# Kernel tuning notes

Hardware: AMD Instinct MI355X
Metric: run time of the kernel (lower is better)

## Reference

```python
"""Hybrid decoder layer with parallel head groups (Hymba-style integration).

Inputs: x (BATCH, SEQ, D_MODEL) float32 plus per-layer parameters stacked on a
leading DEPTH axis. 16 learned meta tokens are prepended, so the trunk runs
on L = SEQ + 16 positions. Each layer does:
  h = x + W_out [ DiffAttn(group A) || ConformerConv(group B) ](RMSNorm(x))
  h = h + W_down relu(W_up RMSNorm(h))^2
The meta tokens are dropped at the end. Output: (BATCH, SEQ, D_MODEL).
"""
import math
import jax, jax.numpy as jnp
from jax import lax

D_MODEL = 1024
BATCH = 4
SEQ = 8192
DEPTH = 1

N_META = 16
D_MIX = D_MODEL
D_ATTN = D_MIX // 2
D_CONV = D_MIX - D_ATTN
ATTN_HEADS = 4
HEAD_DIM = D_ATTN // (2 * ATTN_HEADS)
V_HEAD_DIM = 2 * HEAD_DIM
ROPE_DIM = HEAD_DIM // 4
ROPE_THETA = 500000.0
CONV_WIDTH = 31
D_FF = 4 * D_MODEL
Q_BLOCK = 128
EPS = 1e-6
N_Q_COLS = ATTN_HEADS * 2 * HEAD_DIM
N_K_COLS = ATTN_HEADS * 2 * HEAD_DIM
N_V_COLS = ATTN_HEADS * V_HEAD_DIM
N_C_COLS = 2 * D_CONV
D_IN = N_Q_COLS + N_K_COLS + N_V_COLS + N_C_COLS


def rms_norm(x, g):
    xf = x.astype(jnp.float32)
    y = xf * lax.rsqrt(jnp.mean(xf * xf, axis=-1, keepdims=True) + EPS)
    return (y * g.astype(jnp.float32)).astype(x.dtype)


def layer_norm(x, g, b):
    xf = x.astype(jnp.float32)
    mu = jnp.mean(xf, axis=-1, keepdims=True)
    var = jnp.mean(jnp.square(xf - mu), axis=-1, keepdims=True)
    y = (xf - mu) * lax.rsqrt(var + EPS)
    return (y * g.astype(jnp.float32) + b.astype(jnp.float32)).astype(x.dtype)


def lambda_init(layer_idx):
    return 0.8 - 0.6 * math.exp(-0.3 * layer_idx)


def rope_tables(length):
    inv_freq = ROPE_THETA ** (-jnp.arange(0, ROPE_DIM, 2, dtype=jnp.float32) / ROPE_DIM)
    ang = jnp.arange(length, dtype=jnp.float32)[:, None] * inv_freq[None, :]
    return jnp.cos(ang), jnp.sin(ang)


def apply_partial_rope(t, cos, sin):
    c = cos[None, :, None, None, :].astype(t.dtype)
    s = sin[None, :, None, None, :].astype(t.dtype)
    half = ROPE_DIM // 2
    x1 = t[..., :half]
    x2 = t[..., half:ROPE_DIM]
    rot = jnp.concatenate([x1 * c - x2 * s, x2 * c + x1 * s], axis=-1)
    return jnp.concatenate([rot, t[..., ROPE_DIM:]], axis=-1)


def diff_attention(q, k, v, q_gain, k_gain, lam_q1, lam_k1, lam_q2, lam_k2, subln_gain, lam_init):
    """Causal differential attention. q,k: (B, L, H*2*HEAD_DIM), v: (B, L, H*V_HEAD_DIM).
    Returns (B, L, H*V_HEAD_DIM)."""
    B, L, _ = q.shape
    n_blocks = -(-L // Q_BLOCK)
    Lp = n_blocks * Q_BLOCK
    q = q.reshape(B, L, ATTN_HEADS, 2, HEAD_DIM)
    k = k.reshape(B, L, ATTN_HEADS, 2, HEAD_DIM)
    v = v.reshape(B, L, ATTN_HEADS, V_HEAD_DIM)
    q = rms_norm(q, q_gain)
    k = rms_norm(k, k_gain)
    pad = Lp - L
    q = jnp.pad(q, ((0, 0), (0, pad), (0, 0), (0, 0), (0, 0)))
    k = jnp.pad(k, ((0, 0), (0, pad), (0, 0), (0, 0), (0, 0)))
    v32 = jnp.pad(v, ((0, 0), (0, pad), (0, 0), (0, 0))).astype(jnp.float32)
    cos, sin = rope_tables(Lp)
    q = apply_partial_rope(q, cos, sin)
    k = apply_partial_rope(k, cos, sin)
    lam = (jnp.exp(jnp.sum(lam_q1.astype(jnp.float32) * lam_k1.astype(jnp.float32)))
           - jnp.exp(jnp.sum(lam_q2.astype(jnp.float32) * lam_k2.astype(jnp.float32)))
           + lam_init)
    scale = HEAD_DIM ** -0.5
    key_pos = jnp.arange(Lp)

    def block(i):
        start = i * Q_BLOCK
        qb = lax.dynamic_slice_in_dim(q, start, Q_BLOCK, axis=1)
        s = jnp.einsum('bqhcd,bkhcd->bhcqk', qb, k).astype(jnp.float32) * scale
        q_pos = start + jnp.arange(Q_BLOCK)
        mask = key_pos[None, :] <= q_pos[:, None]
        s = jnp.where(mask[None, None, None], s, -jnp.inf)
        p = jax.nn.softmax(s, axis=-1)
        a = p[:, :, 0] - lam * p[:, :, 1]
        return jnp.einsum('bhqk,bkhe->bqhe', a, v32)

    o = lax.map(block, jnp.arange(n_blocks))
    o = jnp.transpose(o, (1, 0, 2, 3, 4)).reshape(B, Lp, ATTN_HEADS, V_HEAD_DIM)[:, :L]
    o = o.astype(v.dtype)
    o = rms_norm(o, subln_gain) * (1.0 - lam_init)
    return o.reshape(B, L, ATTN_HEADS * V_HEAD_DIM)


def conformer_conv(u, conv_w, conv_b, ln_g, ln_b):
    """u: (B, L, 2*D_CONV) pointwise-projected input. GLU -> causal depthwise conv ->
    LayerNorm over channels -> swish. Returns (B, L, D_CONV); the closing pointwise
    projection is the conv group's slice of the shared output projection."""
    a, g = jnp.split(u, 2, axis=-1)
    h = a * jax.nn.sigmoid(g)
    h = lax.conv_general_dilated(
        h, conv_w[:, None, :].astype(h.dtype), window_strides=(1,),
        padding=[(CONV_WIDTH - 1, 0)],
        dimension_numbers=('NWC', 'WIO', 'NWC'),
        feature_group_count=D_CONV) + conv_b.astype(h.dtype)
    h = layer_norm(h, ln_g, ln_b)
    return jax.nn.silu(h)


def setup_inputs(seed: int = 0) -> dict:
    key = jax.random.key(seed)
    ks = jax.random.split(key, 20)
    f = jnp.float32
    n = lambda k, shape, s: (jax.random.normal(k, shape, f) * s).astype(f)
    return {
        "x": n(ks[0], (BATCH, SEQ, D_MODEL), 1.0),
        "meta_tokens": n(ks[1], (N_META, D_MODEL), 1.0),
        "norm1_gain": 1.0 + n(ks[2], (DEPTH, D_MODEL), 0.02),
        "w_in": n(ks[3], (DEPTH, D_MODEL, D_IN), D_MODEL ** -0.5),
        "q_norm_gain": 1.0 + n(ks[4], (DEPTH, HEAD_DIM), 0.02),
        "k_norm_gain": 1.0 + n(ks[5], (DEPTH, HEAD_DIM), 0.02),
        "lambda_q1": n(ks[6], (DEPTH, HEAD_DIM), 0.1),
        "lambda_k1": n(ks[7], (DEPTH, HEAD_DIM), 0.1),
        "lambda_q2": n(ks[8], (DEPTH, HEAD_DIM), 0.1),
        "lambda_k2": n(ks[9], (DEPTH, HEAD_DIM), 0.1),
        "subln_gain": 1.0 + n(ks[10], (DEPTH, V_HEAD_DIM), 0.02),
        "conv_w": n(ks[11], (DEPTH, CONV_WIDTH, D_CONV), CONV_WIDTH ** -0.5),
        "conv_b": n(ks[12], (DEPTH, D_CONV), 0.02),
        "conv_ln_gain": 1.0 + n(ks[13], (DEPTH, D_CONV), 0.02),
        "conv_ln_bias": n(ks[14], (DEPTH, D_CONV), 0.02),
        "w_out": n(ks[15], (DEPTH, D_MIX, D_MODEL), D_MIX ** -0.5),
        "norm2_gain": 1.0 + n(ks[16], (DEPTH, D_MODEL), 0.02),
        "w_up": n(ks[17], (DEPTH, D_MODEL, D_FF), D_MODEL ** -0.5),
        "w_down": n(ks[18], (DEPTH, D_FF, D_MODEL), D_FF ** -0.5),
    }


def reference(x, meta_tokens, norm1_gain, w_in, q_norm_gain, k_norm_gain,
              lambda_q1, lambda_k1, lambda_q2, lambda_k2, subln_gain,
              conv_w, conv_b, conv_ln_gain, conv_ln_bias, w_out,
              norm2_gain, w_up, w_down):
    B = x.shape[0]
    meta = jnp.broadcast_to(meta_tokens[None].astype(x.dtype), (B, N_META, D_MODEL))
    h = jnp.concatenate([meta, x], axis=1)
    for l in range(DEPTH):
        hn = rms_norm(h, norm1_gain[l])
        proj = jnp.einsum('bld,de->ble', hn, w_in[l])
        q = proj[..., :N_Q_COLS]
        k = proj[..., N_Q_COLS:N_Q_COLS + N_K_COLS]
        v = proj[..., N_Q_COLS + N_K_COLS:N_Q_COLS + N_K_COLS + N_V_COLS]
        u = proj[..., N_Q_COLS + N_K_COLS + N_V_COLS:]
        attn_out = diff_attention(q, k, v, q_norm_gain[l], k_norm_gain[l],
                                  lambda_q1[l], lambda_k1[l], lambda_q2[l], lambda_k2[l],
                                  subln_gain[l], lambda_init(l))
        conv_out = conformer_conv(u, conv_w[l], conv_b[l],
                                  conv_ln_gain[l], conv_ln_bias[l])
        mixed = jnp.concatenate([attn_out, conv_out], axis=-1)
        h = h + jnp.einsum('ble,ed->bld', mixed, w_out[l])
        hn = rms_norm(h, norm2_gain[l])
        a = jax.nn.relu(jnp.einsum('bld,df->blf', hn, w_up[l]))
        h = h + jnp.einsum('blf,fd->bld', a * a, w_down[l])
    return h[:, N_META:]
```

## Files before the change

### kernel.hip

```cpp
#include <hip/hip_cooperative_groups.h>
#include <cmath>
#include <hip/hip_runtime.h>
#include <cstdio>
#include <cstdint>
namespace pg8 {
#define PG8_LAS __attribute__((address_space(3)))
typedef unsigned short bf16_t;
typedef short bf16x8 __attribute__((ext_vector_type(8)));
typedef float f32x4 __attribute__((ext_vector_type(4)));
typedef unsigned u32x4 __attribute__((ext_vector_type(4)));
constexpr int BM = 256, BK = 64, HALF = 128, HTB = HALF * BK * 2  , STAGE_BYTES = 8 * HTB, NXCD = 8, WGM = 8;

__host__ __device__ __forceinline__ int lds_byte(int r, int c) { const int st = (r >> 4) * 2 + (c >> 5), rr = r & 15, cc = c & 31, ob = rr * 64 + cc * 2; return st * 1024 + (ob ^ (((ob >> 9) & 1) << 5)); }
__host__ __device__ __forceinline__ void stage_rc(int b, int& R, int& C) { const int st = b / 1024, sb = b % 1024, swz = sb ^ (((sb >> 9) & 1) << 5); R = (st >> 1) * 16 + swz / 64; C = (st & 1) * 32 + (swz % 64) / 2; }
__host__ __device__ __forceinline__ int perm32(int rho) { const int n = rho >> 4, i = rho & 15; return 8 * (i >> 2) + 4 * n + (i & 3); }

struct Unit { int pm, pn; };
struct Gemm { const bf16_t* A; const bf16_t* Bt; int M, N, K; };

struct StaticOrder {
    int nM, nN, nwg, G, c;
    __host__ __device__ void init(int M, int N, int G_, int c_) { nM = M / BM; nN = N / BM; nwg = nM * nN; G = G_; c = c_; }
    __host__ __device__ bool next(int i, Unit& u) const {
        const long L = (long)i * G + c; if (L >= nwg) return false;
// ... 720 lines not shown
  if(hi==0)wsf[32+r32]=l_reg;asm volatile("s_waitcnt lgkmcnt(0)":::"memory");
  float rli[16];
  #pragma unroll
  for(int r=0;r<16;++r)rli[r]=__builtin_amdgcn_rcpf(wsf[32+crow(r,hi)]);
  { bf16*park=(bf16*)(shm+V2_LDS_OST)+wid*4096;
    if(MODE==0){
      #pragma unroll
      for(int r=0;r<16;++r){const int orow=crow(r,hi);
        #pragma unroll
        for(int d0=0;d0<4;++d0)park[orow*128+d0*32+r32]=__float2bfloat16(o[d0][r]*rli[r]);}
      asm volatile("s_waitcnt lgkmcnt(0)":::"memory");
    } else {
      #pragma unroll
      for(int r=0;r<16;++r){const int orow=crow(r,hi);
        #pragma unroll
        for(int d0=0;d0<4;++d0){const float o1=__bfloat162float(park[orow*128+d0*32+r32]); park[orow*128+d0*32+r32]=__float2bfloat16(o1-lam*(o[d0][r]*rli[r]));}}
      asm volatile("s_waitcnt lgkmcnt(0)":::"memory");
      bf16*Ow=Ou+(long)(wid*QBLK)*PO;
      const int ch=lane&15; const f32x4v g0=*(const f32x4v*)(subg+8*ch), g1=*(const f32x4v*)(subg+8*ch+4);
      #pragma unroll
      for(int i=0;i<8;++i){const int row=i*4+(lane>>4); const u32x4 v=*(const u32x4*)(park+row*128+ch*8);
        float d[8]; d[0]=__uint_as_float(v.x<<16);d[1]=__uint_as_float(v.x&0xffff0000u);d[2]=__uint_as_float(v.y<<16);d[3]=__uint_as_float(v.y&0xffff0000u);d[4]=__uint_as_float(v.z<<16);d[5]=__uint_as_float(v.z&0xffff0000u);d[6]=__uint_as_float(v.w<<16);d[7]=__uint_as_float(v.w&0xffff0000u);
        float ss=(d[0]*d[0]+d[1]*d[1])+(d[2]*d[2]+d[3]*d[3])+(d[4]*d[4]+d[5]*d[5])+(d[6]*d[6]+d[7]*d[7]);
        ss+=__shfl_xor(ss,1);ss+=__shfl_xor(ss,2);ss+=__shfl_xor(ss,4);ss+=__shfl_xor(ss,8);
        const float rs=__builtin_amdgcn_rsqf(ss*(1.0f/128.0f)+1e-6f)*oscale;
        u32x4 w; w.x=cvtpk_s(d[0]*rs*g0[0],d[1]*rs*g0[1]); w.y=cvtpk_s(d[2]*rs*g0[2],d[3]*rs*g0[3]); w.z=cvtpk_s(d[4]*rs*g1[0],d[5]*rs*g1[1]); w.w=cvtpk_s(d[6]*rs*g1[2],d[7]*rs*g1[3]);
        ATTN_STORE16(Ow+(long)row*PO+ch*8,w);}
      asm volatile("s_waitcnt lgkmcnt(0)":::"memory");
    } }
  asm volatile("s_waitcnt lgkmcnt(0)\n\ts_barrier":::"memory");
  #undef DMA_K
  #undef DMA_V
  #undef CMASK
  #undef ROT
}
#undef SBAR
#undef WAIT_BAR

}
namespace cg = cooperative_groups;
constexpr int NWAVES = 8;
constexpr int NB = 4, SEQ = 8192, DM = 1024, NMETA = 16, DIN = 2560, DFF = 4096, DCONV = 512, CONVW = 31;
constexpr int MX = NB * SEQ;
constexpr int MP = MX + 256;
constexpr int SPAD = pg8::SPAD;
constexpr float EPS = 1e-6f;
constexpr size_t MiB = 1u << 20;
constexpr size_t WS_CTL = 0, WS_WIN = 1 * MiB, WS_WOUT = 6 * MiB, WS_WUP = 8 * MiB, WS_WDN = 16 * MiB, WS_ROPE = 24 * MiB, WS_SSQ = 25 * MiB, WS_RN = 27 * MiB,
                 WS_H1B = 28 * MiB, WS_MIX = 92 * MiB, WS_HB = 156 * MiB, WS_XN = 156 * MiB, WS_O = 156 * MiB, WS_Q = 222 * MiB, WS_K = 254 * MiB, WS_V = 287 * MiB, WS_G = 320 * MiB,
                 WS_END = 412 * MiB;
static_assert(WS_XN + (size_t)MP * DM * 2 <= WS_Q && WS_K + (size_t)NB * SPAD * 512 * 2 <= WS_V && WS_G + (size_t)NB * SPAD * 512 * 2 <= WS_HB + (size_t)MX * DFF * 2 && WS_HB + (size_t)MX * DFF * 2 <= WS_END, "d_ws map");
constexpr int RING_BYTES = 131072, LDS_BYTES = 147456;

#define LAS __attribute__((address_space(3)))
typedef unsigned short bf16;
typedef unsigned v4u __attribute__((ext_vector_type(4)));
typedef float f32x4 __attribute__((ext_vector_type(4)));
typedef float f32x2 __attribute__((ext_vector_type(2)));
#define LDS_WAIT() asm volatile("s_waitcnt lgkmcnt(0)" ::: "memory")
__device__ __forceinline__ unsigned pk2(float lo, float hi) { return pg8::cvt_pk_bf16(lo, hi); }
__device__ __forceinline__ float bf_lo(unsigned u) { return __uint_as_float(u << 16); }
__device__ __forceinline__ float bf_hi(unsigned u) { return __uint_as_float(u & 0xffff0000u); }
__device__ __forceinline__ float wave_sum(float v) {
#pragma unroll
    for (int o = 1; o < 64; o <<= 1) v += __shfl_xor(v, o);
    return v;
}

#define XB_TMO      128
#define XB_XCNT(j)  (256  + 64 * (j))
#define XB_XSUB(j)  (1280 + 64 * (j))
#define XB_XGEN(j)  (2304 + 64 * (j))
#define XB_TOP      3328
#define XB_TOPGEN   3392
#define XCD_BAR_WORDS 3456
#define XB_SPIN_CAP (1u << 18)

__device__ __forceinline__ unsigned xb_ld(unsigned* p)              { return __hip_atomic_load(p, __ATOMIC_RELAXED, __HIP_MEMORY_SCOPE_AGENT); }
__device__ __forceinline__ unsigned xb_add(unsigned* p, unsigned v) { return __hip_atomic_fetch_add(p, v, __ATOMIC_RELAXED, __HIP_MEMORY_SCOPE_AGENT); }
__device__ __forceinline__ unsigned xb_xcc_id() { return (unsigned)__builtin_amdgcn_s_getreg((3 << 11) | 20) & 0xFu; }
#define XB_SPIN(cond, bar) do { unsigned _sp = 0; while (cond) { __builtin_amdgcn_s_sleep(1); \
    if ((++_sp & 255u) == 0u) { if (xb_ld(&(bar)[XB_TMO])) break; if (_sp > XB_SPIN_CAP) { atomicAdd(&(bar)[XB_TMO], 1u); break; } } } } while (0)

struct XcdBarrier {
    unsigned* bar; unsigned x;
    volatile LAS unsigned* st;
};

__device__ __forceinline__ XcdBarrier xcd_barrier_post(unsigned* bar, volatile LAS unsigned* st) {
    XcdBarrier b; b.bar = bar; b.x = xb_xcc_id(); b.st = st;
    if (threadIdx.x == 0) (void)xb_add(&bar[XB_XCNT(b.x)], 1u);
    return b;
}
__device__ __forceinline__ void xcd_barrier_complete(unsigned* bar, unsigned x, unsigned& nloc, unsigned& nx) {
    const unsigned G = gridDim.x * gridDim.y * gridDim.z;
    unsigned sum, cnt, mine, sp = 0u;
    for (;;) {
        sum = 0u; cnt = 0u; mine = 0u;
#pragma unroll
        for (unsigned j = 0; j < 16; ++j) { const unsigned c = xb_ld(&bar[XB_XCNT(j)]); sum += c; cnt += (c > 0u) ? 1u : 0u; mine = (j == x) ? c : mine; }
        if (sum == G) break;
        __builtin_amdgcn_s_sleep(1);
        if ((++sp & 255u) == 0u) { if (xb_ld(&bar[XB_TMO])) break; if (sp > XB_SPIN_CAP) { atomicAdd(&bar[XB_TMO], 1u); break; } }
    }
    nloc = mine > 0u ? mine : 1u; nx = cnt > 0u ? cnt : 1u;
}

__device__ __forceinline__ void xcd_barrier(const XcdBarrier& b) {
    asm volatile("s_waitcnt vmcnt(0)" ::: "memory");
    __syncthreads();
    if (threadIdx.x == 0) {
        unsigned* bar = b.bar;
        __builtin_amdgcn_s_waitcnt(0);
        unsigned nloc = b.st[0], nx = b.st[1];
        if (nloc == 0u) { xcd_barrier_complete(bar, b.x, nloc, nx); b.st[0] = nloc; b.st[1] = nx; }
        const unsigned old = xb_add(&bar[XB_XSUB(b.x)], 1u);
        const unsigned gen = old / nloc;
        if (old + 1u == (gen + 1u) * nloc) {
            __builtin_amdgcn_fence(__ATOMIC_RELEASE, "agent");
            asm volatile("s_waitcnt vmcnt(0)" ::: "memory");
            const unsigned og = xb_add(&bar[XB_TOP], 1u);
            const unsigned tg = og / nx;
            if (og + 1u == (tg + 1u) * nx) xb_add(&bar[XB_TOPGEN], 1u);
            else XB_SPIN(xb_ld(&bar[XB_TOPGEN]) == tg, bar);
            __builtin_amdgcn_fence(__ATOMIC_ACQUIRE, "agent");
            xb_add(&bar[XB_XGEN(b.x)], 1u);
            asm volatile("s_waitcnt vmcnt(0)" ::: "memory");
        } else {
            XB_SPIN(xb_ld(&bar[XB_XGEN(b.x)]) == gen, bar);
            __builtin_amdgcn_fence(__ATOMIC_ACQUIRE, "agent");
            asm volatile("s_waitcnt vmcnt(0)" ::: "memory");
        }
    }
    __syncthreads();
}

__device__ __forceinline__ float dpp_add(float v, const int ctrl_sel) {
    int t;
    if (ctrl_sel == 0) t = __builtin_amdgcn_update_dpp(0, __float_as_int(v), 0xB1, 0xF, 0xF, true);
    else if (ctrl_sel == 1) t = __builtin_amdgcn_update_dpp(0, __float_as_int(v), 0x4E, 0xF, 0xF, true);
    else if (ctrl_sel == 2) t = __builtin_amdgcn_update_dpp(0, __float_as_int(v), 0x141, 0xF, 0xF, true);
    else t = __builtin_amdgcn_update_dpp(0, __float_as_int(v), 0x140, 0xF, 0xF, true);
    return v + __int_as_float(t);
}
__device__ __forceinline__ float wave_sum_fast(float v) {
    v = dpp_add(v, 0); v = dpp_add(v, 1); v = dpp_add(v, 2); v = dpp_add(v, 3);
    { auto rr = __builtin_amdgcn_permlane16_swap(__float_as_uint(v), __float_as_uint(v), false, false); v = __uint_as_float(rr[0]) + __uint_as_float(rr[1]); }
    { auto rr = __builtin_amdgcn_permlane32_swap(__float_as_uint(v), __float_as_uint(v), false, false); v = __uint_as_float(rr[0]) + __uint_as_float(rr[1]); }
    return v;
}

struct Args { const float* in[19]; float* out; unsigned char* ws; float inv_freq[8]; };
enum { I_X = 0, I_META, I_G1, I_WIN, I_QG, I_KG, I_LQ1, I_LK1, I_LQ2, I_LK2, I_SUBLN, I_CW, I_CB, I_CLG, I_CLB, I_WOUT, I_G2, I_WUP, I_WDN };

__device__ __forceinline__ void p0_transpose_item(const float* W, int K, int N, bf16* WT, int out_row0, int n0, int k0, const float* kscale, LAS float* scr, int lane) {
    float tv[32], ts[32];
#pragma unroll
    for (int i = 0; i < 32; ++i) { const int kk = 2 * i + (lane >> 5); tv[i] = W[(size_t)(k0 + kk) * N + n0 + (lane & 31)]; ts[i] = kscale ? kscale[k0 + kk] : 1.0f; }
#pragma unroll
    for (int i = 0; i < 32; ++i) { const int kk = 2 * i + (lane >> 5); scr[kk * 33 + (lane & 31)] = tv[i] * ts[i]; }
    LDS_WAIT(); asm volatile("" ::: "memory");
    const int c = lane & 7;
#pragma unroll
    for (int j = 0; j < 4; ++j) { const int n = (lane >> 3) + 8 * j; const LAS float* s = scr + (8 * c) * 33 + n;
        v4u o; o.x = pk2(s[0 * 33], s[1 * 33]); o.y = pk2(s[2 * 33], s[3 * 33]); o.z = pk2(s[4 * 33], s[5 * 33]); o.w = pk2(s[6 * 33], s[7 * 33]);
        *(v4u*)(WT + (size_t)(out_row0 + n) * K + k0 + 8 * c) = o; }
    LDS_WAIT(); asm volatile("" ::: "memory");
}
__device__ __forceinline__ int win_pcol(int lc) {
    if (lc < 1024) { const int l = lc & 255; return (lc & ~255) + 128 * ((l >> 5) & 1) + 32 * (l >> 6) + (l & 31); }
    if (lc < 1536) return lc;
    if (lc < 2048) { const int ch = lc - 1536; return 1536 + 256 * (ch >> 7) + (ch & 127); }
    const int ch = lc - 2048; return 1536 + 256 * (ch >> 7) + 128 + (ch & 127);
}

__device__ __forceinline__ void p0_prologue(const Args& A, unsigned char* ws, LAS unsigned char* lds, int vcu, int G, int wave, int lane) {
    LAS float* scr = (LAS float*)(lds + wave * 16384);
    const int gw = vcu * NWAVES + wave, NGW = G * NWAVES;
    bf16* Win_t = (bf16*)(ws + WS_WIN); bf16* Wout_t = (bf16*)(ws + WS_WOUT); bf16* Wup_t = (bf16*)(ws + WS_WUP); bf16* Wdn_t = (bf16*)(ws + WS_WDN);
    constexpr int I_IN = (DM / 64) * (DIN / 32), I_OUT = (DM / 64) * (DM / 32), I_UP = (DM / 64) * (DFF / 32), I_DN = (DFF / 64) * (DM / 32);
    constexpr int NITEMS = I_IN + I_OUT + I_UP + I_DN;
    for (int it = gw; it < NITEMS; it += NGW) {
        int r = it;
        if (r < I_IN) { const int nblk = DIN / 32, kb = r / nblk, nb = r % nblk; p0_transpose_item(A.in[I_WIN], DM, DIN, Win_t, win_pcol(32 * nb), 32 * nb, 64 * kb, nullptr, scr, lane); continue; } r -= I_IN;
        if (r < I_OUT) { const int nblk = DM / 32, kb = r / nblk, nb = r % nblk; p0_transpose_item(A.in[I_WOUT], DM, DM, Wout_t, 32 * nb, 32 * nb, 64 * kb, nullptr, scr, lane); continue; } r -= I_OUT;
        if (r < I_UP) { const int nblk = DFF / 32, kb = r / nblk, nb = r % nblk; p0_transpose_item(A.in[I_WUP], DM, DFF, Wup_t, 32 * nb, 32 * nb, 64 * kb, A.in[I_G2], scr, lane); continue; } r -= I_UP;
        { const int nblk = DM / 32, kb = r / nblk, nb = r % nblk; p0_transpose_item(A.in[I_WDN], DFF, DM, Wdn_t, 32 * nb, 32 * nb, 64 * kb, nullptr, scr, lane); }
    }
    {
        bf16* XN = (bf16*)(ws + WS_XN);
        f32x4 g[4];
#pragma unroll
        for (int j = 0; j < 4; ++j) g[j] = ((const f32x4*)A.in[I_G1])[lane + 64 * j];
        for (int m0 = gw; m0 < MX + NMETA; m0 += 4 * NGW) {
            f32x4 v[4][4];
#pragma unroll
            for (int q = 0; q < 4; ++q) { const int m = m0 + q * NGW; const bool ok = m < MX + NMETA;
                const float* src = !ok ? A.in[I_X] : (m < MX) ? A.in[I_X] + (size_t)m * DM : A.in[I_META] + (size_t)(m - MX) * DM;
                const f32x4* xr = (const f32x4*)src + lane;
#pragma unroll
                for (int j = 0; j < 4; ++j) v[q][j] = xr[64 * j]; }
#pragma unroll
            for (int q = 0; q < 4; ++q) { const int m = m0 + q * NGW; if (m >= MX + NMETA) continue;
                float s = 0.f;
#pragma unroll
                for (int j = 0; j < 4; ++j) s += (v[q][j].x * v[q][j].x + v[q][j].y * v[q][j].y) + (v[q][j].z * v[q][j].z + v[q][j].w * v[q][j].w);
                const float ms = wave_sum_fast(s) * (1.f / DM) + EPS; const float rs = __builtin_amdgcn_rsqf(ms);
                if (lane == 0 && m < MX) ((float*)(ws + WS_RN))[m] = ms * rs;
                unsigned long long* o8 = (unsigned long long*)(XN + (size_t)m * DM) + lane;
#pragma unroll
                for (int j = 0; j < 4; ++j) { const f32x4 y = v[q][j] * rs * g[j]; o8[64 * j] = (unsigned long long)pk2(y.x, y.y) | ((unsigned long long)pk2(y.z, y.w) << 32); } }
        }
    }
    {
        float* rope = (float*)(ws + WS_ROPE);
        const int pos = gw * 64 + lane;
        if (pos < SEQ + NMETA) {
#pragma unroll
            for (int i = 0; i < 8; ++i) {
                const float angf = (float)pos * A.inv_freq[i];
                const double rev = (double)angf * 0.15915494309189533577; const double fr = rev - __builtin_rint(rev);
                const float f = (float)fr;
                rope[pos * 16 + i] = __builtin_amdgcn_cosf(f); rope[pos * 16 + 8 + i] = __builtin_amdgcn_sinf(f); } }
    }
    {
        bf16* KB = (bf16*)(ws + WS_K); bf16* VB = (bf16*)(ws + WS_V); bf16* GB = (bf16*)(ws + WS_G);
        for (int it = gw; it < NB * 48 * 3; it += NGW) { const int which = it / (NB * 48), r = it % (NB * 48), b = r / 48, rr = r % 48;
            bf16* p = which == 0 ? KB + (size_t)(b * SPAD + 16 + rr) * 512 : which == 1 ? VB + (size_t)(b * SPAD + 16 + rr) * 512 : GB + (size_t)(b * SPAD + rr) * 512;
            ((v4u*)p)[lane] = (v4u){0u, 0u, 0u, 0u}; }
    }
}

__device__ __forceinline__ void meta_proj(const Args& A, unsigned char* ws, LAS unsigned char* lds, int vcu, int wave, int lane) {
    typedef short bf16x8 __attribute__((ext_vector_type(8)));
    const int fr = lane & 15, fq = lane >> 4;
    const int item = vcu * 2 + (wave >> 2), kc = wave & 3;
    const int kind = item < 8 ? 0 : item < 16 ? 1 : 2, g = kind == 2 ? item - 16 : (item & 7);
    const bf16* XNm = (const bf16*)(ws + WS_XN) + (size_t)(MX + fr) * DM + 8 * fq + 256 * kc;
    const bf16* Wt = (const bf16*)(ws + WS_WIN);
    const bf16* brow[4];
#pragma unroll
    for (int nb = 0; nb < 4; ++nb) { const int lc = kind == 0 ? 512 + 64 * g + 16 * nb + fr : kind == 1 ? 1024 + 64 * g + 16 * nb + fr : (nb < 2 ? 1536 + 32 * g + 16 * nb + fr : 2048 + 32 * g + 16 * (nb - 2) + fr);
        brow[nb] = Wt + (size_t)(win_pcol(lc & ~31) + (lc & 31)) * DM + 8 * fq + 256 * kc; }
    bf16x8 af[8], bf[8][4];
#pragma unroll
    for (int ks = 0; ks < 8; ++ks) { af[ks] = *(const bf16x8*)(XNm + 32 * ks);
#pragma unroll
        for (int nb = 0; nb < 4; ++nb) bf[ks][nb] = *(const bf16x8*)(brow[nb] + 32 * ks); }
    asm volatile("" ::: "memory");
    f32x4 acc[4];
#pragma unroll
    for (int nb = 0; nb < 4; ++nb) acc[nb] = (f32x4){0.f, 0.f, 0.f, 0.f};
#pragma unroll
    for (int ks = 0; ks < 8; ++ks)
#pragma unroll
        for (int nb = 0; nb < 4; ++nb) acc[nb] = __builtin_amdgcn_mfma_f32_16x16x32_bf16(bf[ks][nb], af[ks], acc[nb], 0, 0, 0);
    LAS f32x4* red = (LAS f32x4*)lds;
#pragma unroll
    for (int nb = 0; nb < 4; ++nb) red[(wave * 4 + nb) * 64 + lane] = acc[nb];
    __syncthreads();
    if (kc == 0) {
#pragma unroll
        for (int nb = 0; nb < 4; ++nb) acc[nb] = (red[((wave + 0) * 4 + nb) * 64 + lane] + red[((wave + 1) * 4 + nb) * 64 + lane]) + (red[((wave + 2) * 4 + nb) * 64 + lane] + red[((wave + 3) * 4 + nb) * 64 + lane]);
        if (kind == 0) {
            float ss = 0.f;
#pragma unroll
            for (int nb = 0; nb < 4; ++nb) ss += (acc[nb][0] * acc[nb][0] + acc[nb][1] * acc[nb][1]) + (acc[nb][2] * acc[nb][2] + acc[nb][3] * acc[nb][3]);
            ss += __shfl_xor(ss, 16); ss += __shfl_xor(ss, 32);
            const float rs = __builtin_amdgcn_rsqf(ss * (1.0f / 64.0f) + EPS);
#pragma unroll
            for (int nb = 0; nb < 4; ++nb) acc[nb] = acc[nb] * rs * *(const f32x4*)(A.in[I_KG] + 16 * nb + 4 * fq);
            f32x4 p; p[0] = __shfl_xor(acc[0][0], 32); p[1] = __shfl_xor(acc[0][1], 32); p[2] = __shfl_xor(acc[0][2], 32); p[3] = __shfl_xor(acc[0][3], 32);
            const float* rp = (const float*)(ws + WS_ROPE) + fr * 16 + 4 * (fq & 1);
            const f32x4 c = *(const f32x4*)rp, s = *(const f32x4*)(rp + 8);
            const float sg = (fq & 2) ? 1.f : -1.f;
            acc[0] = acc[0] * c + (p * s) * sg;
        }
        if (kind == 2) {
#pragma unroll
            for (int nb = 0; nb < 2; ++nb)
#pragma unroll
                for (int e = 0; e < 4; ++e) acc[nb][e] = acc[nb][e] * __builtin_amdgcn_rcpf(1.0f + __builtin_amdgcn_exp2f(-1.4426950408889634f * acc[nb + 2][e]));
        }
        bf16* dst = kind == 0 ? (bf16*)(ws + WS_K) : kind == 1 ? (bf16*)(ws + WS_V) : (bf16*)(ws + WS_G);
        const int r0 = kind == 2 ? 48 + fr : fr, c0 = (kind == 2 ? 32 * g : 64 * g) + 4 * fq, nnb = kind == 2 ? 2 : 4;
#pragma unroll 1
        for (int b = 0; b < NB; ++b) { bf16* o = dst + (size_t)(b * SPAD + r0) * 512 + c0;
#pragma unroll
            for (int nb = 0; nb < 4; ++nb) if (nb < nnb) *(unsigned long long*)(o + 16 * nb) = (unsigned long long)pk2(acc[nb][0], acc[nb][1]) | ((unsigned long long)pk2(acc[nb][2], acc[nb][3]) << 32); }
    }
    __syncthreads();
}

constexpr int CONV_R = 32;
__device__ __forceinline__ void conv_phase(const Args& A, unsigned char* ws, LAS unsigned char* lds, int vcu, int G, int wave, int lane) {
    LAS float* cbuf = (LAS float*)lds;
    const bf16* GB = (const bf16*)(ws + WS_G); bf16* MIX = (bf16*)(ws + WS_MIX);
    const int cp = (wave & 3) * 64 + lane, half = wave >> 2;
    f32x2 w[CONVW];
#pragma unroll
    for (int j = 0; j < CONVW; ++j) w[j] = *(const f32x2*)(A.in[I_CW] + j * DCONV + 2 * cp);
    const f32x2 bias = *(const f32x2*)(A.in[I_CB] + 2 * cp);
    const f32x4 lg0 = *(const f32x4*)(A.in[I_CLG] + lane * 8), lg1 = *(const f32x4*)(A.in[I_CLG] + lane * 8 + 4), lb0 = *(const f32x4*)(A.in[I_CLB] + lane * 8), lb1 = *(const f32x4*)(A.in[I_CLB] + lane * 8 + 4);
    const int nit = (MX / (2 * CONV_R) - vcu + G - 1) / G;
#define CONV_SRC(k) (GB + (size_t)((((vcu + ((k) >> 1) * G) * 2 * CONV_R + half * CONV_R + ((k) & 1) * 16) >> 13) * SPAD + 34 + (((vcu + ((k) >> 1) * G) * 2 * CONV_R + half * CONV_R + ((k) & 1) * 16) & 8191)) * 512 + 2 * cp)
#define CONV_LOAD(buf, k) do { const bf16* gs_ = CONV_SRC(k); _Pragma("unroll") for (int i = 0; i < 46; ++i) buf[i] = *(const unsigned*)(gs_ + (size_t)i * 512); } while (0)
#define CONV_FMA(buf, k) do { f32x2 acc[16]; _Pragma("unroll") for (int o = 0; o < 16; ++o) acc[o] = bias; \
        _Pragma("unroll") for (int i = 0; i < 46; ++i) { const f32x2 x = {bf_lo(buf[i]), bf_hi(buf[i])}; _Pragma("unroll") for (int o = 0; o < 16; ++o) { const int j = i - o; if (j >= 0 && j < CONVW) acc[o] += w[j] * x; } } \
        _Pragma("unroll") for (int o = 0; o < 16; ++o) *(LAS f32x2*)(cbuf + (half * CONV_R + ((k) & 1) * 16 + o) * DCONV + 2 * cp) = acc[o]; } while (0)
    unsigned bufA[46], bufB[46];
    if (nit > 0) CONV_LOAD(bufA, 0);
#pragma unroll 1
    for (int n = 0; n < nit; ++n) {
        const int it = vcu + n * G;
        CONV_LOAD(bufB, 2 * n + 1);
        CONV_FMA(bufA, 2 * n);
        if (n + 1 < nit) CONV_LOAD(bufA, 2 * n + 2);
        CONV_FMA(bufB, 2 * n + 1);
        __syncthreads();
#pragma unroll
        for (int rr = 0; rr < 8; ++rr) { const int lr = wave * 8 + rr;
            f32x4 x0 = *(const LAS f32x4*)(cbuf + lr * DCONV + lane * 8), x1 = *(const LAS f32x4*)(cbuf + lr * DCONV + lane * 8 + 4);
            const float mu = wave_sum_fast((x0[0] + x0[1]) + (x0[2] + x0[3]) + (x1[0] + x1[1]) + (x1[2] + x1[3])) * (1.f / DCONV);
            x0 = x0 - mu; x1 = x1 - mu;
            const float var = wave_sum_fast((x0[0] * x0[0] + x0[1] * x0[1]) + (x0[2] * x0[2] + x0[3] * x0[3]) + (x1[0] * x1[0] + x1[1] * x1[1]) + (x1[2] * x1[2] + x1[3] * x1[3])) * (1.f / DCONV);
            const float rs = __builtin_amdgcn_rsqf(var + EPS);
            x0 = x0 * rs * lg0 + lb0; x1 = x1 * rs * lg1 + lb1;
#pragma unroll
            for (int e = 0; e < 4; ++e) { x0[e] = x0[e] * __builtin_amdgcn_rcpf(1.0f + __builtin_amdgcn_exp2f(-1.4426950408889634f * x0[e])); x1[e] = x1[e] * __builtin_amdgcn_rcpf(1.0f + __builtin_amdgcn_exp2f(-1.4426950408889634f * x1[e])); }
            *(v4u*)(MIX + (size_t)(it * 2 * CONV_R + lr) * DM + 512 + lane * 8) = pg8::pack8(x0, x1); }
        __syncthreads();
    }
#undef CONV_SRC
#undef CONV_LOAD
#undef CONV_FMA
}

__device__ __forceinline__ void combine_phase(const Args& A, unsigned char* ws, int vcu, int G, int wave, int lane) {
    const bf16* OB = (const bf16*)(ws + WS_O); bf16* MIX = (bf16*)(ws + WS_MIX);
    const float d1 = wave_sum(A.in[I_LQ1][lane] * A.in[I_LK1][lane]), d2 = wave_sum(A.in[I_LQ2][lane] * A.in[I_LK2][lane]);
    const float lam_init = 0.2f;
    const float lam = __builtin_amdgcn_exp2f(d1 * 1.4426950408889634f) - __builtin_amdgcn_exp2f(d2 * 1.4426950408889634f) + lam_init;
    const int h = lane >> 4, q = lane & 15;
    const f32x4 sg0 = *(const f32x4*)(A.in[I_SUBLN] + 8 * q), sg1 = *(const f32x4*)(A.in[I_SUBLN] + 8 * q + 4);
    const int gw = vcu * NWAVES + wave, NGW = G * NWAVES;
    for (int row = gw; row < MX; row += NGW) {
        const bf16* o1 = OB + (size_t)row * 1024 + h * 256 + 8 * q;
        const v4u a = *(const v4u*)o1, bq = *(const v4u*)(o1 + 128);
        f32x4 d0, d1v;
        d0[0] = bf_lo(a.x) - lam * bf_lo(bq.x); d0[1] = bf_hi(a.x) - lam * bf_hi(bq.x); d0[2] = bf_lo(a.y) - lam * bf_lo(bq.y); d0[3] = bf_hi(a.y) - lam * bf_hi(bq.y);
        d1v[0] = bf_lo(a.z) - lam * bf_lo(bq.z); d1v[1] = bf_hi(a.z) - lam * bf_hi(bq.z); d1v[2] = bf_lo(a.w) - lam * bf_lo(bq.w); d1v[3] = bf_hi(a.w) - lam * bf_hi(bq.w);
        float ss = (d0[0] * d0[0] + d0[1] * d0[1]) + (d0[2] * d0[2] + d0[3] * d0[3]) + (d1v[0] * d1v[0] + d1v[1] * d1v[1]) + (d1v[2] * d1v[2] + d1v[3] * d1v[3]);
        ss += __shfl_xor(ss, 1); ss += __shfl_xor(ss, 2); ss += __shfl_xor(ss, 4); ss += __shfl_xor(ss, 8);
        const float rs = __builtin_amdgcn_rsqf(ss * (1.f / 128.f) + EPS) * (1.0f - lam_init);
        *(v4u*)(MIX + (size_t)row * DM + h * 128 + 8 * q) = pg8::pack8(d0 * rs * sg0, d1v * rs * sg1);
    }
}

__global__ void __launch_bounds__(NWAVES * 64, 2) hymba_fwd(Args args) {
    extern __shared__ __attribute__((aligned(16))) unsigned char lds[];
    cg::grid_group grid = cg::this_grid();
    LAS unsigned char* ldsl = (LAS unsigned char*)lds;
    volatile LAS unsigned* MISC = (volatile LAS unsigned*)(ldsl + LDS_BYTES - 256);
    if (threadIdx.x < 32) MISC[threadIdx.x] = 0u;
    __syncthreads();
    const XcdBarrier bar = xcd_barrier_post((unsigned*)(args.ws + WS_CTL) + 4096, MISC + 8);
    const int G = gridDim.x; const int bx = blockIdx.x; const int vcu = (G % 8 == 0) ? (bx % 8) * (G / 8) + bx / 8 : bx;
#ifndef PROBE_DUP
#define PROBE_DUP 0
#endif
#define REP(mask) for (int rep_ = 0; rep_ < (((PROBE_DUP) & (mask)) ? 2 : 1); ++rep_)
#define PHASE_VARS() unsigned char* ws = args.ws; int tid_ = threadIdx.x; asm volatile("" : "+v"(tid_)); const int lane = tid_ & 63, wave = __builtin_amdgcn_readfirstlane(tid_ >> 6); (void)lane; (void)wave

    REP(1) { PHASE_VARS(); p0_prologue(args, ws, ldsl, vcu, G, wave, lane); }
    if (args.ws == nullptr) grid.sync();
    xcd_barrier(bar);

    REP(2) {
        PHASE_VARS();
        if (vcu < 16 && G >= 16) meta_proj(args, ws, ldsl, vcu, wave, lane);
        pg8::Gemm g{(bf16*)(ws + WS_XN), (bf16*)(ws + WS_WIN), MX, DIN, DM}; pg8::StaticOrder S; S.init(MX, DIN, G, bx);
        pg8::EpiInProj E{(bf16*)(ws + WS_Q), (bf16*)(ws + WS_K), (bf16*)(ws + WS_V), (bf16*)(ws + WS_G), args.in[I_QG], args.in[I_KG], (const float*)(ws + WS_ROPE)};
        pg8::gemm_phase<pg8::EpiInProj, pg8::StaticOrder, PG8_ALIGN, PG8_SP2>(ldsl, g, S, E);
    }
    xcd_barrier(bar);

    REP(4) { PHASE_VARS(); conv_phase(args, ws, ldsl, vcu, G, wave, lane); }
    REP(8) {
        PHASE_VARS();
        static_assert(attn_body::V2_LDS_BYTES <= LDS_BYTES - 256, "attention LDS");
        const float dq1 = wave_sum(args.in[I_LQ1][lane] * args.in[I_LK1][lane]), dq2 = wave_sum(args.in[I_LQ2][lane] * args.in[I_LK2][lane]);
        const float lam_init = 0.2f;
        const float lam = __builtin_amdgcn_exp2f(dq1 * 1.4426950408889634f) - __builtin_amdgcn_exp2f(dq2 * 1.4426950408889634f) + lam_init;
        for (int vv = vcu; vv < 256; vv += G) {
            const int bh = vv >> 4, s = vv & 15;
            const int b = bh >> 2, head = bh & 3;
            const attn_body::bf16* Kh = (const attn_body::bf16*)(ws + WS_K) + (size_t)(b * SPAD) * 512 + head * 128;
            const attn_body::bf16* Vh = (const attn_body::bf16*)(ws + WS_V) + (size_t)(b * SPAD) * 512 + head * 128;
            for (int i = 0; i < 2; ++i) {
                const int qb = i ? 31 - s : s;
                const int q0 = qb * 256;
                const attn_body::bf16* Qu = (const attn_body::bf16*)(ws + WS_Q) + (size_t)(b * SEQ + q0) * 512 + head * 128;
                attn_body::bf16* Mu = (attn_body::bf16*)(ws + WS_MIX) + (size_t)(b * SEQ + q0) * 1024 + head * 128;
                attn_body::attn_unit128<0>(q0, Qu, Kh, Vh, Mu, (char*)lds, lam, 1.0f - lam_init, args.in[I_SUBLN]);
                attn_body::attn_unit128<1>(q0, Qu + 64, Kh + 64, Vh, Mu, (char*)lds, lam, 1.0f - lam_init, args.in[I_SUBLN]);
            }
        }
    }
    xcd_barrier(bar);

    REP(32) {
        PHASE_VARS();
        pg8::Gemm g{(bf16*)(ws + WS_MIX), (bf16*)(ws + WS_WOUT), MX, DM, DM}; pg8::StaticOrder S; S.init(MX, DM, G, bx);
        pg8::EpiOut E{(const bf16*)(ws + WS_XN), (const float*)(ws + WS_RN), args.in[I_G1], (bf16*)(ws + WS_H1B), (float*)(ws + WS_SSQ)};
        pg8::gemm_phase<pg8::EpiOut, pg8::StaticOrder, PG8_ALIGN, PG8_SP2>(ldsl, g, S, E);
    }
    xcd_barrier(bar);

    REP(64) {
        PHASE_VARS();
        pg8::Gemm g{(bf16*)(ws + WS_H1B), (bf16*)(ws + WS_WUP), MX, DFF, DM}; pg8::StaticOrder S; S.init(MX, DFF, G, bx);
        pg8::EpiUp E{(bf16*)(ws + WS_HB), (const float*)(ws + WS_SSQ)};
        pg8::gemm_phase<pg8::EpiUp, pg8::StaticOrder, PG8_ALIGN, PG8_SP2>(ldsl, g, S, E);
    }
    xcd_barrier(bar);

    {
        PHASE_VARS();
        pg8::Gemm g{(bf16*)(ws + WS_HB), (bf16*)(ws + WS_WDN), MX, DM, DFF}; pg8::StaticOrder S; S.init(MX, DM, G, bx);
        pg8::EpiDown E{(const bf16*)(ws + WS_H1B), args.out};
        pg8::gemm_phase<pg8::EpiDown, pg8::StaticOrder, PG8_ALIGN, PG8_SP2>(ldsl, g, S, E);
    }
#undef PHASE_VARS
#undef REP
}

extern "C" void kernel_launch(void* const* d_in, const int* in_sizes, int n_in, void* d_out, int out_size, void* d_ws, size_t ws_size, hipStream_t stream) {
    static int grid = 0;
    if (grid == 0) {
        if (n_in != 19 || in_sizes[0] != MX * DM || out_size != MX * DM || ws_size < WS_END) { fprintf(stderr, "kernel_launch: unexpected shapes: n_in %d, in0 %d, out %d, ws %zu (need %zu); nothing launched\n", n_in, n_in > 0 ? in_sizes[0] : -1, out_size, ws_size, (size_t)WS_END); grid = -1; return; }
        int dev = 0, cus = 0, per_cu = 0;
        if (hipGetDevice(&dev) != hipSuccess || hipDeviceGetAttribute(&cus, hipDeviceAttributeMultiprocessorCount, dev) != hipSuccess) { fprintf(stderr, "kernel_launch: device query failed\n"); grid = -1; return; }
        if (hipFuncSetAttribute((const void*)hymba_fwd, hipFuncAttributeMaxDynamicSharedMemorySize, LDS_BYTES) != hipSuccess) { fprintf(stderr, "kernel_launch: hipFuncSetAttribute failed\n"); grid = -1; return; }
        if (hipOccupancyMaxActiveBlocksPerMultiprocessor(&per_cu, (const void*)hymba_fwd, NWAVES * 64, LDS_BYTES) != hipSuccess || per_cu < 1) { fprintf(stderr, "kernel_launch: occupancy query says %d\n", per_cu); per_cu = 1; }
        (void)hipGetLastError();
        grid = cus * 1;
        fprintf(stderr, "kernel_launch: grid %d (occupancy query %d per CU)\n", grid, per_cu);
    }
    if (grid < 0) return;
    Args a{};
    for (int i = 0; i < 19; ++i) a.in[i] = (const float*)d_in[i];
    a.out = (float*)d_out; a.ws = (unsigned char*)d_ws;
    for (int i = 0; i < 8; ++i) a.inv_freq[i] = (float)pow(500000.0, -(double)i / 8.0);
    if (hipMemsetAsync((char*)d_ws + WS_CTL, 0, 65536, stream) != hipSuccess) { fprintf(stderr, "kernel_launch: hipMemsetAsync failed\n"); return; }
    void* kargs[] = {&a};
    const hipError_t le = hipLaunchCooperativeKernel((const void*)hymba_fwd, dim3(grid), dim3(NWAVES * 64), kargs, LDS_BYTES, stream);
    if (le != hipSuccess) fprintf(stderr, "kernel_launch: cooperative launch failed: %s (grid %d)\n", hipGetErrorName(le), grid);
}
```

Baseline: 1.195 ms.

## Schedule conv work dynamically via atomic queue after attention phase

```diff
diff --git a/kernel.hip b/kernel.hip
--- a/kernel.hip
+++ b/kernel.hip
@@ -1046,22 +1046,29 @@
     for (int j = 0; j < CONVW; ++j) w[j] = *(const f32x2*)(A.in[I_CW] + j * DCONV + 2 * cp);
     const f32x2 bias = *(const f32x2*)(A.in[I_CB] + 2 * cp);
     const f32x4 lg0 = *(const f32x4*)(A.in[I_CLG] + lane * 8), lg1 = *(const f32x4*)(A.in[I_CLG] + lane * 8 + 4), lb0 = *(const f32x4*)(A.in[I_CLB] + lane * 8), lb1 = *(const f32x4*)(A.in[I_CLB] + lane * 8 + 4);
-    const int nit = (MX / (2 * CONV_R) - vcu + G - 1) / G;
-#define CONV_SRC(k) (GB + (size_t)((((vcu + ((k) >> 1) * G) * 2 * CONV_R + half * CONV_R + ((k) & 1) * 16) >> 13) * SPAD + 34 + (((vcu + ((k) >> 1) * G) * 2 * CONV_R + half * CONV_R + ((k) & 1) * 16) & 8191)) * 512 + 2 * cp)
-#define CONV_LOAD(buf, k) do { const bf16* gs_ = CONV_SRC(k); _Pragma("unroll") for (int i = 0; i < 46; ++i) buf[i] = *(const unsigned*)(gs_ + (size_t)i * 512); } while (0)
-#define CONV_FMA(buf, k) do { f32x2 acc[16]; _Pragma("unroll") for (int o = 0; o < 16; ++o) acc[o] = bias; \
+    constexpr int NITEMS = MX / (2 * CONV_R);
+    unsigned* cq = (unsigned*)(ws + WS_CTL) + 32;
+    volatile LAS unsigned* TK = (volatile LAS unsigned*)(lds + LDS_BYTES - 256 + 64);
+    if (wave == 0 && lane == 0) { TK[0] = __hip_atomic_fetch_add(cq, 1u, __ATOMIC_RELAXED, __HIP_MEMORY_SCOPE_AGENT); TK[1] = __hip_atomic_fetch_add(cq, 1u, __ATOMIC_RELAXED, __HIP_MEMORY_SCOPE_AGENT); }
+    __syncthreads();
+    int it = (int)TK[0], nxt = (int)TK[1];
+    __syncthreads();
+#define CONV_SRC(item, sub) (GB + (size_t)(((((item) * 2 * CONV_R + half * CONV_R + (sub) * 16) >> 13) * SPAD) + 34 + (((item) * 2 * CONV_R + half * CONV_R + (sub) * 16) & 8191)) * 512 + 2 * cp)
+#define CONV_LOAD(buf, item, sub) do { const bf16* gs_ = CONV_SRC(item, sub); _Pragma("unroll") for (int i = 0; i < 46; ++i) buf[i] = *(const unsigned*)(gs_ + (size_t)i * 512); } while (0)
+#define CONV_FMA(buf, sub) do { f32x2 acc[16]; _Pragma("unroll") for (int o = 0; o < 16; ++o) acc[o] = bias; \
         _Pragma("unroll") for (int i = 0; i < 46; ++i) { const f32x2 x = {bf_lo(buf[i]), bf_hi(buf[i])}; _Pragma("unroll") for (int o = 0; o < 16; ++o) { const int j = i - o; if (j >= 0 && j < CONVW) acc[o] += w[j] * x; } } \
-        _Pragma("unroll") for (int o = 0; o < 16; ++o) *(LAS f32x2*)(cbuf + (half * CONV_R + ((k) & 1) * 16 + o) * DCONV + 2 * cp) = acc[o]; } while (0)
+        _Pragma("unroll") for (int o = 0; o < 16; ++o) *(LAS f32x2*)(cbuf + (half * CONV_R + (sub) * 16 + o) * DCONV + 2 * cp) = acc[o]; } while (0)
     unsigned bufA[46], bufB[46];
-    if (nit > 0) CONV_LOAD(bufA, 0);
+    if (it < NITEMS) CONV_LOAD(bufA, it, 0);
 #pragma unroll 1
-    for (int n = 0; n < nit; ++n) {
-        const int it = vcu + n * G;
-        CONV_LOAD(bufB, 2 * n + 1);
-        CONV_FMA(bufA, 2 * n);
-        if (n + 1 < nit) CONV_LOAD(bufA, 2 * n + 2);
-        CONV_FMA(bufB, 2 * n + 1);
+    while (it < NITEMS) {
+        if (wave == 0 && lane == 0) TK[0] = __hip_atomic_fetch_add(cq, 1u, __ATOMIC_RELAXED, __HIP_MEMORY_SCOPE_AGENT);
+        CONV_LOAD(bufB, it, 1);
+        CONV_FMA(bufA, 0);
+        if (nxt < NITEMS) CONV_LOAD(bufA, nxt, 0);
+        CONV_FMA(bufB, 1);
         __syncthreads();
+        const int nn = (int)TK[0];
 #pragma unroll
         for (int rr = 0; rr < 8; ++rr) { const int lr = wave * 8 + rr;
             f32x4 x0 = *(const LAS f32x4*)(cbuf + lr * DCONV + lane * 8), x1 = *(const LAS f32x4*)(cbuf + lr * DCONV + lane * 8 + 4);
@@ -1074,6 +1081,7 @@
             for (int e = 0; e < 4; ++e) { x0[e] = x0[e] * __builtin_amdgcn_rcpf(1.0f + __builtin_amdgcn_exp2f(-1.4426950408889634f * x0[e])); x1[e] = x1[e] * __builtin_amdgcn_rcpf(1.0f + __builtin_amdgcn_exp2f(-1.4426950408889634f * x1[e])); }
             *(v4u*)(MIX + (size_t)(it * 2 * CONV_R + lr) * DM + 512 + lane * 8) = pg8::pack8(x0, x1); }
         __syncthreads();
+        it = nxt; nxt = nn;
     }
 #undef CONV_SRC
 #undef CONV_LOAD
@@ -1129,7 +1137,6 @@
     }
     xcd_barrier(bar);
 
-    REP(4) { PHASE_VARS(); conv_phase(args, ws, ldsl, vcu, G, wave, lane); }
     REP(8) {
         PHASE_VARS();
         static_assert(attn_body::V2_LDS_BYTES <= LDS_BYTES - 256, "attention LDS");
@@ -1151,6 +1158,7 @@
             }
         }
     }
+    REP(4) { PHASE_VARS(); conv_phase(args, ws, ldsl, vcu, G, wave, lane); }
     xcd_barrier(bar);
 
     REP(32) {
```

New measurement: 1.191 ms. Within noise of the previous version (-0.4%).
